# Kernel optimization log

Measured on AMD Instinct MI355X. Metric: run time of the kernel, lower is better.

## Reference

```python
import math
import jax, jax.numpy as jnp
from jax import lax

D_MODEL = 1024
BATCH = 8
SEQ = 2048
DEPTH = 4

CHUNK = 64
Q_BLOCK = 128
N_MEM = 256
EPS = 1e-6
F32 = jnp.float32

GLA_HEADS = 4
GLA_DK = 32
GLA_DV = 64
GLA_GATE_RANK = 16
GLA_GATE_TAU = 16.0
GLA_QK = GLA_HEADS * GLA_DK
GLA_V = GLA_HEADS * GLA_DV
S5_GROUPS = 16
S5_GROUP_CH = 16
S5_STATE = 64
S5_WIDTH = S5_GROUPS * S5_GROUP_CH
S5_DT_MIN = 1e-3
S5_DT_MAX = 1e-1
FOX_HEADS = 8
FOX_DH = 64
FOX_W = FOX_HEADS * FOX_DH
XA_HEADS = 4
XA_DH = D_MODEL // XA_HEADS
D_FF = 2816
N_BRANCH = 3
IN_SIZES = (GLA_QK, GLA_QK, GLA_V, GLA_V, GLA_GATE_RANK, S5_WIDTH, FOX_W, FOX_W, FOX_W, FOX_HEADS, N_BRANCH * D_MODEL)
D_IN = GLA_QK + GLA_QK + GLA_V + GLA_V + GLA_GATE_RANK + S5_WIDTH + 3 * FOX_W + FOX_HEADS + N_BRANCH * D_MODEL


def rms_norm(x, g):
    xf = x.astype(F32)
    y = xf * lax.rsqrt(jnp.mean(xf * xf, axis=-1, keepdims=True) + EPS)
    return (y * g.astype(F32)).astype(x.dtype)


def swiglu(h, w_gu, w_down):
    gate, up = jnp.split(h @ w_gu, 2, axis=-1)
    return (jax.nn.silu(gate) * up) @ w_down


def split_cols(p, sizes):
    outs, off = [], 0
    for s in sizes:
        outs.append(p[..., off:off + s])
        off += s
    return outs


def gla_chunked(q, k, v, log_a):
    b, l, h, dk = q.shape
    dv = v.shape[-1]
    n = l // CHUNK

    def to_chunks(t):
        return t.astype(F32).reshape(b, n, CHUNK, h, t.shape[-1]).transpose(0, 3, 1, 2, 4)

    qc = to_chunks(q) * (dk ** -0.5)
    kc = to_chunks(k)
    vc = to_chunks(v)
    g = jnp.cumsum(to_chunks(log_a), axis=3)
    g_last = g[:, :, :, -1:, :]
    eg, ieg = jnp.exp(g), jnp.exp(-g)
    q_fwd = qc * eg
    a_fwd = jnp.einsum('bhnid,bhnjd->bhnij', q_fwd, kc * ieg)
    a_bwd = jnp.einsum('bhnid,bhnjd->bhnij', qc * ieg, kc * eg)
    lower = jnp.tril(jnp.ones((CHUNK, CHUNK), dtype=bool))
    attn = jnp.where(lower, a_fwd, a_bwd)
    o_intra = jnp.einsum('bhnij,bhnje->bhnie', attn, vc)
    ds = jnp.einsum('bhncd,bhnce->nbhde', kc * jnp.exp(g_last - g), vc)
    decay = jnp.exp(g_last[:, :, :, 0, :]).transpose(2, 0, 1, 3)

    def step(s, inp):
        d, dsn = inp
        return d[..., None] * s + dsn, s

    _, s_prev = lax.scan(step, jnp.zeros((b, h, dk, dv), F32), (decay, ds))
    o_inter = jnp.einsum('bhncd,nbhde->bhnce', q_fwd, s_prev)
    o = (o_intra + o_inter).transpose(0, 2, 3, 1, 4).reshape(b, l, h, dv)
    return o.astype(v.dtype)


def s5_ssm(u, a_re, a_im, log_dt, b_re, b_im, c_re, c_im, d_skip):
    bsz, l, _ = u.shape
    uf = u.astype(F32).reshape(bsz, l, S5_GROUPS, S5_GROUP_CH)
    lam_re = jnp.minimum(a_re.astype(F32), -1e-4)
    lam_im = a_im.astype(F32)
    dt = jnp.exp(log_dt.astype(F32))[:, None]
    mag = jnp.exp(lam_re * dt)
    ab_re = mag * jnp.cos(lam_im * dt)
    ab_im = mag * jnp.sin(lam_im * dt)
    den = lam_re * lam_re + lam_im * lam_im
    z_re = ((ab_re - 1.0) * lam_re + ab_im * lam_im) / den
    z_im = (ab_im * lam_re - (ab_re - 1.0) * lam_im) / den
    br, bi = b_re.astype(F32), b_im.astype(F32)
    bb_re = z_re[..., None] * br - z_im[..., None] * bi
    bb_im = z_re[..., None] * bi + z_im[..., None] * br
    bu_re = jnp.einsum('gph,blgh->blgp', bb_re, uf)
    bu_im = jnp.einsum('gph,blgh->blgp', bb_im, uf)

    def combine(e1, e2):
        a1r, a1i, b1r, b1i = e1
        a2r, a2i, b2r, b2i = e2
        return (a2r * a1r - a2i * a1i, a2r * a1i + a2i * a1r,
                a2r * b1r - a2i * b1i + b2r, a2r * b1i + a2i * b1r + b2i)

    shp = bu_re.shape
    _, _, x_re, x_im = lax.associative_scan(
        combine, (jnp.broadcast_to(ab_re, shp), jnp.broadcast_to(ab_im, shp), bu_re, bu_im), axis=1)
    y = (jnp.einsum('ghp,blgp->blgh', c_re.astype(F32), x_re)
         - jnp.einsum('ghp,blgp->blgh', c_im.astype(F32), x_im))
    y = y + d_skip.astype(F32).reshape(S5_GROUPS, S5_GROUP_CH) * uf
    return y.reshape(bsz, l, S5_WIDTH).astype(u.dtype)


def forgetting_attention(q, k, v, log_f):
    b, l, h, dh = q.shape
    fcum = jnp.cumsum(log_f, axis=1).transpose(0, 2, 1)
    qh, kh, vh = (t.transpose(0, 2, 1, 3) for t in (q, k, v))
    scale = dh ** -0.5
    neg = jnp.finfo(F32).min
    outs = []
    for i in range(l // Q_BLOCK):
        s0, s1 = i * Q_BLOCK, (i + 1) * Q_BLOCK
        logits = (jnp.einsum('bhqd,bhkd->bhqk', qh[:, :, s0:s1], kh[:, :, :s1]).astype(F32) * scale
                  + fcum[:, :, s0:s1, None] - fcum[:, :, None, :s1])
        mask = (s0 + jnp.arange(Q_BLOCK))[:, None] >= jnp.arange(s1)[None, :]
        p = jax.nn.softmax(jnp.where(mask, logits, neg), axis=-1)
        outs.append(jnp.einsum('bhqk,bhkd->bhqd', p.astype(vh.dtype), vh[:, :, :s1]))
    o = jnp.concatenate(outs, axis=2)
    return o.transpose(0, 2, 1, 3).reshape(b, l, h * dh)


def hybrid_mixer(h, w_in, gla_gate_w, gla_gate_b, gla_norm_g, w_gla_up,
                 s5_a_re, s5_a_im, s5_log_dt, s5_b_re, s5_b_im, s5_c_re, s5_c_im, s5_d,
                 s5_glu_w, s5_glu_b, w_s5_up, fox_f_b, w_fox_up, w_mix_out):
    b, l, _ = h.shape
    (gq, gk, gv, gr, gdown, su, fq, fk, fv, ff, gates) = split_cols(h @ w_in, IN_SIZES)
    log_a = jax.nn.log_sigmoid((gdown @ gla_gate_w + gla_gate_b).astype(F32)) / GLA_GATE_TAU
    o = gla_chunked(gq.reshape(b, l, GLA_HEADS, GLA_DK), gk.reshape(b, l, GLA_HEADS, GLA_DK),
                    gv.reshape(b, l, GLA_HEADS, GLA_DV), log_a.reshape(b, l, GLA_HEADS, GLA_DK))
    o = rms_norm(o, gla_norm_g.reshape(GLA_HEADS, GLA_DV)).reshape(b, l, GLA_V)
    gla_out = (o * jax.nn.silu(gr)) @ w_gla_up
    y = jax.nn.gelu(s5_ssm(su, s5_a_re, s5_a_im, s5_log_dt, s5_b_re, s5_b_im, s5_c_re, s5_c_im, s5_d))
    s5_out = (y * jax.nn.sigmoid(y @ s5_glu_w + s5_glu_b)) @ w_s5_up
    log_f = jax.nn.log_sigmoid(ff.astype(F32) + fox_f_b.astype(F32))
    fo = forgetting_attention(fq.reshape(b, l, FOX_HEADS, FOX_DH), fk.reshape(b, l, FOX_HEADS, FOX_DH),
                              fv.reshape(b, l, FOX_HEADS, FOX_DH), log_f)
    fox_out = fo @ w_fox_up
    g = jax.nn.sigmoid(gates.reshape(b, l, N_BRANCH, D_MODEL))
    mix = g[:, :, 0] * gla_out + g[:, :, 1] * s5_out + g[:, :, 2] * fox_out
    return mix @ w_mix_out


def memory_cross_attention(h, mem_n, w_q, w_kv, w_o):
    b, l, _ = h.shape
    m = mem_n.shape[1]
    q = (h @ w_q).reshape(b, l, XA_HEADS, XA_DH)
    k, v = jnp.split(mem_n @ w_kv, 2, axis=-1)
    k = k.reshape(b, m, XA_HEADS, XA_DH)
    v = v.reshape(b, m, XA_HEADS, XA_DH)
    logits = jnp.einsum('blhd,bmhd->bhlm', q, k).astype(F32) * (XA_DH ** -0.5)
    p = jax.nn.softmax(logits, axis=-1)
    o = jnp.einsum('bhlm,bmhd->blhd', p.astype(v.dtype), v).reshape(b, l, D_MODEL)
    return o @ w_o


def _normal(key, shape, scale):
    return jax.random.normal(key, shape, F32) * scale


def _gain(key, shape):
    return 1.0 + 0.02 * jax.random.normal(key, shape, F32)


def setup_inputs(seed: int = 0) -> dict:
    key = jax.random.key(seed)
    ks = list(jax.random.split(key, 48))
    L, D, P, G, HC = DEPTH, D_MODEL, S5_STATE, S5_GROUPS, S5_GROUP_CH
    inp = {}
    inp['x'] = _normal(ks[0], (BATCH, SEQ, D), 1.0)
    inp['mem'] = _normal(ks[1], (BATCH, N_MEM, D), 1.0)
    inp['ffn1_pre_g'] = _gain(ks[2], (L, D))
    inp['ffn1_w_gu'] = _normal(ks[3], (L, D, 2 * D_FF), D ** -0.5)
    inp['ffn1_w_down'] = _normal(ks[4], (L, D_FF, D), D_FF ** -0.5)
    inp['ffn1_post_g'] = _gain(ks[5], (L, D))
    inp['mix_pre_g'] = _gain(ks[6], (L, D))
    inp['w_in'] = _normal(ks[7], (L, D, D_IN), D ** -0.5)
    inp['gla_gate_w'] = _normal(ks[8], (L, GLA_GATE_RANK, GLA_QK), GLA_GATE_RANK ** -0.5)
    inp['gla_gate_b'] = _normal(ks[9], (L, GLA_QK), 0.1)
    inp['gla_norm_g'] = _gain(ks[10], (L, GLA_V))
    inp['w_gla_up'] = _normal(ks[11], (L, GLA_V, D), GLA_V ** -0.5)
    inp['s5_a_re'] = -0.5 + _normal(ks[12], (L, G, P), 0.01)
    inp['s5_a_im'] = jnp.pi * jnp.arange(P, dtype=F32) + _normal(ks[13], (L, G, P), 0.01)
    inp['s5_log_dt'] = jax.random.uniform(ks[14], (L, G), F32, math.log(S5_DT_MIN), math.log(S5_DT_MAX))
    inp['s5_b_re'] = _normal(ks[15], (L, G, P, HC), (HC ** -0.5) * math.sqrt(0.5))
    inp['s5_b_im'] = _normal(ks[16], (L, G, P, HC), (HC ** -0.5) * math.sqrt(0.5))
    inp['s5_c_re'] = _normal(ks[17], (L, G, HC, P), (P ** -0.5) * math.sqrt(0.5))
    inp['s5_c_im'] = _normal(ks[18], (L, G, HC, P), (P ** -0.5) * math.sqrt(0.5))
    inp['s5_d'] = _normal(ks[19], (L, S5_WIDTH), 1.0)
    inp['s5_glu_w'] = _normal(ks[20], (L, S5_WIDTH, S5_WIDTH), S5_WIDTH ** -0.5)
    inp['s5_glu_b'] = _normal(ks[21], (L, S5_WIDTH), 0.01)
    inp['w_s5_up'] = _normal(ks[22], (L, S5_WIDTH, D), S5_WIDTH ** -0.5)
    inp['fox_f_b'] = 2.0 + _normal(ks[23], (L, FOX_HEADS), 0.1)
    inp['w_fox_up'] = _normal(ks[24], (L, FOX_W, D), FOX_W ** -0.5)
    inp['w_mix_out'] = _normal(ks[25], (L, D, D), D ** -0.5)
    inp['mix_post_g'] = _gain(ks[26], (L, D))
    inp['xa_pre_g'] = _gain(ks[27], (L, D))
    inp['xa_mem_g'] = _gain(ks[28], (L, D))
    inp['xa_w_q'] = _normal(ks[29], (L, D, D), D ** -0.5)
    inp['xa_w_kv'] = _normal(ks[30], (L, D, 2 * D), D ** -0.5)
    inp['xa_w_o'] = _normal(ks[31], (L, D, D), D ** -0.5)
    inp['xa_post_g'] = _gain(ks[32], (L, D))
    inp['ffn2_pre_g'] = _gain(ks[33], (L, D))
    inp['ffn2_w_gu'] = _normal(ks[34], (L, D, 2 * D_FF), D ** -0.5)
    inp['ffn2_w_down'] = _normal(ks[35], (L, D_FF, D), D_FF ** -0.5)
    inp['ffn2_post_g'] = _gain(ks[36], (L, D))
    return inp


def reference(x, mem, ffn1_pre_g, ffn1_w_gu, ffn1_w_down, ffn1_post_g,
              mix_pre_g, w_in, gla_gate_w, gla_gate_b, gla_norm_g, w_gla_up,
              s5_a_re, s5_a_im, s5_log_dt, s5_b_re, s5_b_im, s5_c_re, s5_c_im, s5_d,
              s5_glu_w, s5_glu_b, w_s5_up, fox_f_b, w_fox_up, w_mix_out, mix_post_g,
              xa_pre_g, xa_mem_g, xa_w_q, xa_w_kv, xa_w_o, xa_post_g,
              ffn2_pre_g, ffn2_w_gu, ffn2_w_down, ffn2_post_g):
    for l in range(DEPTH):
        h = rms_norm(x, ffn1_pre_g[l])
        x = x + 0.5 * rms_norm(swiglu(h, ffn1_w_gu[l], ffn1_w_down[l]), ffn1_post_g[l])
        h = rms_norm(x, mix_pre_g[l])
# ... rest of the reference not shown
```

## Files before the change

kernel.hip:

```cpp
#include <hip/hip_runtime.h>
#include <hip/hip_cooperative_groups.h>
#include <cstdio>
#include <cstdint>
namespace cg = cooperative_groups;
namespace pg8 {
#define PG8_LAS __attribute__((address_space(3)))
typedef unsigned short bf16_t;
typedef short bf16x8 __attribute__((ext_vector_type(8)));
typedef float f32x4 __attribute__((ext_vector_type(4)));
typedef unsigned u32x4 __attribute__((ext_vector_type(4)));
constexpr int BM = 256, BK = 64, HALF = 128, HTB = HALF * BK * 2  , STAGE_BYTES = 8 * HTB, NXCD = 8, WGM = 8;

__host__ __device__ __forceinline__ int lds_byte(int r, int c) { const int st = (r >> 4) * 2 + (c >> 5), rr = r & 15, cc = c & 31, ob = rr * 64 + cc * 2; return st * 1024 + (ob ^ (((ob >> 9) & 1) << 5)); }
__host__ __device__ __forceinline__ void stage_rc(int b, int& R, int& C) { const int st = b / 1024, sb = b % 1024, swz = sb ^ (((sb >> 9) & 1) << 5); R = (st >> 1) * 16 + swz / 64; C = (st & 1) * 32 + (swz % 64) / 2; }
__host__ __device__ __forceinline__ int perm32(int rho) { const int n = rho >> 4, i = rho & 15; return 8 * (i >> 2) + 4 * n + (i & 3); }

struct Unit { int pm, pn; };
struct Gemm { const bf16_t* A; const bf16_t* Bt; int M, N, K; };

struct StaticOrder {
    int nM, nN, nwg, G, c;
    __host__ __device__ void init(int M, int N, int G_, int c_) { nM = M / BM; nN = N / BM; nwg = nM * nN; G = G_; c = c_; }
    __host__ __device__ bool next(int i, Unit& u) const {
        const long L = (long)i * G + c; if (L >= nwg) return false;
// ... 188 lines not shown
    if constexpr (!ALIGN_EPI) { if (wr == 0) PG8_BAR; }
    PG8_BAR;
    if constexpr (Epi::AFTER_DRAIN) { E.fused(acc, cur, wr, wc, fr, fq, lds, wid, lane); S.done(cur); }
#undef PG8_SA
#undef PG8_SB
#undef PG8_STAGE
#undef PG8_LDA
#undef PG8_LDB
#undef PG8_MMA
#undef PG8_WAIT_V
#undef PG8_WAIT_L
#undef PG8_BAR
#undef PG8_SCHED
}
}
#ifndef EN_S5A
#define EN_S5A 1
#endif
#ifndef EN_GLAA
#define EN_GLAA 1
#endif
#ifndef EN_FOX
#define EN_FOX 1
#endif
#ifndef EN_S5C
#define EN_S5C 1
#endif
#ifndef EN_GLAC
#define EN_GLAC 1
#endif
// ... 106 lines not shown
        ABAR[idx] = make_float2(abr, abi);
        float pr = abr, pi = abi;
#pragma unroll
        for (int s = 0; s < 6; ++s) { const float nr = pr * pr - pi * pi, ni = 2.0f * pr * pi; pr = nr; pi = ni; }
        A64[idx] = make_float2(pr, pi);
        for (int h = 0; h < 16; ++h) { const float br = b_re[idx * 16 + h], bi = b_im[idx * 16 + h]; BBAR[idx * 16 + h] = make_float2(zr * br - zi * bi, zr * bi + zi * br); }
    }
    for (int idx = gtid; idx < 32768; idx += GT) {
        const int j = idx & 7, ln = (idx >> 3) & 63, ks = (idx >> 9) & 3, g = idx >> 11;
        const int k = 32 * ks + 8 * (ln >> 4) + j, h = ln & 15;
        const float v = k < 64 ? c_re[(g * 16 + h) * 64 + k] : -c_im[(g * 16 + h) * 64 + (k - 64)];
        CMAT[idx] = (bf16)f2bf(v);
    }
}
template <bool HASY, bool HASX, bool HASH>
__device__ __forceinline__ void rowop(const float* xin, float* xout, const float* Y, const float* postg, float coef, const float* preg, bf16* H, int nrows, int gw, int NGW, int lane) {
    for (int m = gw; m < nrows; m += NGW) {
        const f32x4* xr = (const f32x4*)(xin + (size_t)m * DM) + lane;
        f32x4 v[4];
#pragma unroll
        for (int j = 0; j < 4; ++j) v[j] = xr[64 * j];
        if (HASY) {
            const f32x4* yr = (const f32x4*)(Y + (size_t)m * DM) + lane; f32x4 y[4]; float s = 0.f;
#pragma unroll
            for (int j = 0; j < 4; ++j) { y[j] = yr[64 * j]; s += (y[j].x * y[j].x + y[j].y * y[j].y) + (y[j].z * y[j].z + y[j].w * y[j].w); }
            const float r = coef / sqrtf(wave_sum(s) * (1.0f / DM) + EPS);
#pragma unroll
            for (int j = 0; j < 4; ++j) { const f32x4 g = ((const f32x4*)postg)[lane + 64 * j]; v[j] += y[j] * g * r; }
        }
        if (HASX) { f32x4* xo = (f32x4*)(xout + (size_t)m * DM) + lane;
#pragma unroll
            for (int j = 0; j < 4; ++j) xo[64 * j] = v[j]; }
        if (HASH) {
            float s2 = 0.f;
#pragma unroll
            for (int j = 0; j < 4; ++j) s2 += (v[j].x * v[j].x + v[j].y * v[j].y) + (v[j].z * v[j].z + v[j].w * v[j].w);
            const float r2 = 1.0f / sqrtf(wave_sum(s2) * (1.0f / DM) + EPS);
            v2u* ho = (v2u*)(H + (size_t)m * DM) + lane;
#pragma unroll
            for (int j = 0; j < 4; ++j) { const f32x4 g = ((const f32x4*)preg)[lane + 64 * j]; v2u w; w.x = pk2(v[j].x * r2 * g.x, v[j].y * r2 * g.y); w.y = pk2(v[j].z * r2 * g.z, v[j].w * r2 * g.w); ho[64 * j] = w; }
// ... 136 lines not shown
    const int b = unit >> 5, n = unit & 31, row0 = b * SEQ + n * 64;
    const bf16* P = (const bf16*)(ws + WS_P);
    const float2* ABAR = (const float2*)(ws + WS_S5P + S5P_ABAR); const float2* A64 = (const float2*)(ws + WS_S5P + S5P_A64);
    const float2* BBAR = (const float2*)(ws + WS_S5P + S5P_BBAR); const bf16* CMAT = (const bf16*)(ws + WS_S5P + S5P_CMAT);
    const float* L = (const float*)(ws + WS_S5L);
    bf16* Xs = (bf16*)(lds + wave * 8704);
    float* us = (float*)(lds + 69632 + wave * 4096);
    bf16* Ys = (bf16*)(lds + 102400);
    __syncthreads();
    for (int gi = 0; gi < 2; ++gi) {
        const int g = 2 * wave + gi;
        LDS_WAIT();
        s5_load_u(P, row0, g, us, lane);
        float xr = 0.f, xi = 0.f;
        { const float2 a64 = A64[g * 64 + lane]; const float* Lb = L + (size_t)((b * 16 + g) * 32) * 128 + lane;
          for (int m = 0; m < n; ++m) { const float lr = Lb[m * 128], lim = Lb[m * 128 + 64]; const float nr = a64.x * xr - a64.y * xi + lr, ni = a64.x * xi + a64.y * xr + lim; xr = nr; xi = ni; } }
        float bre[16], bim[16];
#pragma unroll
        for (int h = 0; h < 16; ++h) { const float2 v = BBAR[(g * 64 + lane) * 16 + h]; bre[h] = v.x; bim[h] = v.y; }
        const float2 ab = ABAR[g * 64 + lane];
        bf16x8 cfr[4];
#pragma unroll
        for (int ks = 0; ks < 4; ++ks) cfr[ks] = *(const bf16x8*)(CMAT + ((size_t)((g * 4 + ks) * 64 + lane)) * 8);
        const float dsk = tab[19][l * 256 + g * 16 + li];
        for (int half = 0; half < 2; ++half) {
            for (int tt = 0; tt < 32; ++tt) { const int t = half * 32 + tt; float bur, bui; s5_bu(us, t, bre, bim, bur, bui);
                const float nr = ab.x * xr - ab.y * xi + bur, ni = ab.x * xi + ab.y * xr + bui; xr = nr; xi = ni;
                Xs[tt * 136 + lane] = (bf16)f2bf(xr); Xs[tt * 136 + 64 + lane] = (bf16)f2bf(xi); }
            LDS_WAIT();
#pragma unroll
            for (int rb = 0; rb < 2; ++rb) { f32x4 acc = (f32x4){0.f, 0.f, 0.f, 0.f};
// ... 33 lines not shown
    const int t = tid >> 3, c8 = tid & 7;
    const bf16* prow = P + (size_t)(row0 + t) * LDP;
    if (need_q) { const v2u w = *(const v2u*)(prow + PC_GQ + h * 32 + 4 * c8); float* d = s.QF + t * 33 + 4 * c8; d[0] = bflo(w.x); d[1] = bfhi(w.x); d[2] = bflo(w.y); d[3] = bfhi(w.y); }
    { const v2u w = *(const v2u*)(prow + PC_GK + h * 32 + 4 * c8); float* d = s.KI + t * 33 + 4 * c8; d[0] = bflo(w.x); d[1] = bfhi(w.x); d[2] = bflo(w.y); d[3] = bfhi(w.y); }
    { const v4u w = *(const v4u*)(prow + PC_GV + h * 64 + 8 * c8); f32x4* d = (f32x4*)(s.V + t * 64 + 8 * c8); d[0] = (f32x4){bflo(w.x), bfhi(w.x), bflo(w.y), bfhi(w.y)}; d[1] = (f32x4){bflo(w.z), bfhi(w.z), bflo(w.w), bfhi(w.w)}; }
    if (tid < 128) { const int tt = tid >> 1, hf = tid & 1; const v4u w = *(const v4u*)(P + (size_t)(row0 + tt) * LDP + PC_GD + 8 * hf); float* d = s.GD + tt * 16 + 8 * hf;
        d[0] = bflo(w.x); d[1] = bfhi(w.x); d[2] = bflo(w.y); d[3] = bfhi(w.y); d[4] = bflo(w.z); d[5] = bfhi(w.z); d[6] = bflo(w.w); d[7] = bfhi(w.w); }
    __syncthreads();
    const float* gw = tab[8] + l * 2048; const float* gbias = tab[9] + l * 128;
#pragma unroll
    for (int i = 0; i < 4; ++i) { const int d = 4 * c8 + i; float z = gbias[h * 32 + d];
#pragma unroll
        for (int r = 0; r < 16; ++r) z += s.GD[t * 16 + r] * gw[r * 128 + h * 32 + d];
        s.G[t * 33 + d] = logsig(z) * (1.0f / 16.0f); }
    __syncthreads();
    if (tid < 32) { float run = 0.f; for (int tt = 0; tt < 64; ++tt) { run += s.G[tt * 33 + tid]; s.G[tt * 33 + tid] = run; } }
    __syncthreads();
}
__device__ __forceinline__ void gla_passA(unsigned char* ws, const float* const* tab, int l, char* lds, int unit, int tid) {
    const GlaLds s = gla_lds(lds);
    const int b = unit >> 5, n = unit & 31, row0 = b * SEQ + n * 64;
    float* DS = (float*)(ws + WS_DS); float* DEC = (float*)(ws + WS_DEC);
    __syncthreads();
    for (int h = 0; h < 4; ++h) {
        gla_load(ws, tab, l, s, row0, h, tid, false);
        { const int t = tid >> 3, c8 = tid & 7;
#pragma unroll
          for (int i = 0; i < 4; ++i) { const int d = 4 * c8 + i; s.KI[t * 33 + d] *= expf(s.G[63 * 33 + d] - s.G[t * 33 + d]); } }
        __syncthreads();
        { const int d = tid >> 4, e0 = 4 * (tid & 15); f32x4 acc = (f32x4){0.f, 0.f, 0.f, 0.f};
          for (int c = 0; c < 64; ++c) acc += s.KI[c * 33 + d] * *(const f32x4*)(s.V + c * 64 + e0);
// ... 14 lines not shown
        gla_load(ws, tab, l, s, row0, h, tid, true);
        { const int t = tid >> 3, c8 = tid & 7;
#pragma unroll
          for (int i = 0; i < 4; ++i) { const int d = 4 * c8 + i; const float g = s.G[t * 33 + d]; const float eg = expf(g), ieg = expf(-g);
              const float q = s.QF[t * 33 + d] * 0.17677669529663687f, k = s.KI[t * 33 + d];
              s.QF[t * 33 + d] = q * eg; s.QI[t * 33 + d] = q * ieg; s.KI[t * 33 + d] = k * ieg; s.KE[t * 33 + d] = k * eg; } }
        __syncthreads();
        { const int i = tid >> 3, jb = tid & 7;
#pragma unroll
          for (int jj = 0; jj < 8; ++jj) { const int j = jb + 8 * jj; const float* qa = (j <= i) ? s.QF : s.QI; const float* kb = (j <= i) ? s.KI : s.KE; float dot = 0.f;
#pragma unroll
              for (int d = 0; d < 32; ++d) dot += qa[i * 33 + d] * kb[j * 33 + d];
              s.AT[i * 65 + j] = dot; } }
        { const int idx4 = tid * 4, d = idx4 >> 6; f32x4 S = (f32x4){0.f, 0.f, 0.f, 0.f};
          const float* base = DS + (size_t)((b * 4 + h) * 32) * 2048 + idx4; const float* decb = DEC + (size_t)((b * 4 + h) * 32) * 32 + d;
          for (int m = 0; m < n; ++m) { const float dd = decb[m * 32]; const f32x4 v = *(const f32x4*)(base + (size_t)m * 2048); S = S * dd + v; }
          *(f32x4*)(s.SP + idx4) = S; }
        __syncthreads();
        { const int i = tid >> 3, e0 = 8 * (tid & 7); f32x4 a0 = (f32x4){0.f, 0.f, 0.f, 0.f}, a1 = a0;
          for (int j = 0; j < 64; ++j) { const float a = s.AT[i * 65 + j]; a0 += a * *(const f32x4*)(s.V + j * 64 + e0); a1 += a * *(const f32x4*)(s.V + j * 64 + e0 + 4); }
          for (int d = 0; d < 32; ++d) { const float a = s.QF[i * 33 + d]; a0 += a * *(const f32x4*)(s.SP + d * 64 + e0); a1 += a * *(const f32x4*)(s.SP + d * 64 + e0 + 4); }
          float ss = (a0[0] * a0[0] + a0[1] * a0[1]) + (a0[2] * a0[2] + a0[3] * a0[3]) + (a1[0] * a1[0] + a1[1] * a1[1]) + (a1[2] * a1[2] + a1[3] * a1[3]);
          ss += __shfl_xor(ss, 1); ss += __shfl_xor(ss, 2); ss += __shfl_xor(ss, 4);
          const float r = 1.0f / sqrtf(ss * (1.0f / 64.0f) + EPS);
          const v4u gr = *(const v4u*)(P + (size_t)(row0 + i) * LDP + PC_GR + h * 64 + e0);
          const float grv[8] = {bflo(gr.x), bfhi(gr.x), bflo(gr.y), bfhi(gr.y), bflo(gr.z), bfhi(gr.z), bflo(gr.w), bfhi(gr.w)};
          float o[8];
#pragma unroll
          for (int k = 0; k < 8; ++k) { const float v = (k < 4 ? a0[k & 3] : a1[k & 3]) * r * gn[h * 64 + e0 + k]; const float gg = grv[k]; o[k] = v * gg * sigmoidf_(gg); }
          v4u w; w.x = pk2(o[0], o[1]); w.y = pk2(o[2], o[3]); w.z = pk2(o[4], o[5]); w.w = pk2(o[6], o[7]);
          *(v4u*)(BRG + (size_t)(row0 + i) * 256 + h * 64 + e0) = w; }
        __syncthreads();
    }
}

__device__ __forceinline__ void gsync(unsigned char* wsb, unsigned G, int wave_s) {
    unsigned char* wl_ = wsb; asm volatile("" : "+s"(wl_)); unsigned* ctr = (unsigned*)(wl_ + 1024);
    int ln_; asm volatile("v_mbcnt_lo_u32_b32 %0, -1, 0\n\tv_mbcnt_hi_u32_b32 %0, -1, %0" : "=v"(ln_));
    const bool leader = (wave_s == 0) && (ln_ == 0);
    asm volatile("s_waitcnt vmcnt(0)" ::: "memory");
    __syncthreads();
    if (leader) {
        __builtin_amdgcn_fence(__ATOMIC_RELEASE, "agent");
        asm volatile("s_waitcnt vmcnt(0)" ::: "memory");
        const unsigned old = __hip_atomic_fetch_add(ctr, 1u, __ATOMIC_RELAXED, __HIP_MEMORY_SCOPE_AGENT);
        const unsigned want = (old | (G - 1u)) + 1u;
        while (__hip_atomic_load(ctr, __ATOMIC_RELAXED, __HIP_MEMORY_SCOPE_AGENT) < want) __builtin_amdgcn_s_sleep(2);
        __builtin_amdgcn_fence(__ATOMIC_ACQUIRE, "agent");
        asm volatile("s_waitcnt vmcnt(0)" ::: "memory");
    }
// ... 6 lines not shown
    cg::grid_group grid = cg::this_grid();
    constexpr int G = 256; const int bid = blockIdx.x;
    const int wave_s = __builtin_amdgcn_readfirstlane(threadIdx.x >> 6);
    const int NGW = G * NWAVES;
#define TIDS() int tid; { int ln_; asm volatile("v_mbcnt_lo_u32_b32 %0, -1, 0\n\tv_mbcnt_hi_u32_b32 %0, -1, %0" : "=v"(ln_)); tid = wave_s * 64 + ln_; } const int lane = tid & 63, wave = __builtin_amdgcn_readfirstlane(tid >> 6), gw = bid * NWAVES + wave; (void)lane; (void)gw
    if (threadIdx.x < 38) ((const float**)p.ws)[threadIdx.x] = threadIdx.x < 37 ? p.in[threadIdx.x] : (const float*)p.out;
    if (bid == 0 && threadIdx.x >= 64 && threadIdx.x < 128) ((unsigned*)(p.ws + 1024))[threadIdx.x - 64] = 0u;
    grid.sync();
#define PTRS() unsigned char* ws = p.ws; asm volatile("" : "+s"(ws)); const float* const* tab = (const float* const*)ws; (void)tab
#define GSYNC() gsync(p.ws, 256u, wave_s)
#define Wb ((bf16*)(ws + WS_W))
#define P ((bf16*)(ws + WS_P))
#define ACT ((bf16*)(ws + WS_P))
#define H ((bf16*)(ws + WS_H))
#define Y ((float*)(ws + WS_Y))
#define BRG ((bf16*)(ws + WS_BRG))
#define BRS ((bf16*)(ws + WS_BRS))
#define BRF ((bf16*)(ws + WS_BRF))
#define MIXB ((bf16*)(ws + WS_MIXB))
#define Qb ((bf16*)(ws + WS_Q))
#define XO ((bf16*)(ws + WS_XO))
#define KV ((bf16*)(ws + WS_KV))
#define MEMN ((bf16*)(ws + WS_MEMN))
#define X ((float*)tab[37])

#define GEMM(EpiT, epi, Ap, Bp, Mv, Nv, Kv) do { pg8::Gemm g_{(const pg8::bf16_t*)(Ap), (const pg8::bf16_t*)(Bp), (Mv), (Nv), (Kv)}; int bid_ = bid; const int G_ = G; asm volatile("" : "+s"(bid_)); pg8::StaticOrder S_; S_.init((Mv), (Nv), G_, bid_); \
        TIDS(); pg8::gemm_phase<EpiT, pg8::StaticOrder, true, true>(ldsg, g_, S_, epi, tid); __syncthreads(); } while (0)

    { PTRS(); TIDS();
#if EN_CONV
      convert_weights(ws, tab, 0, lds, gw, NGW, wave, lane);
      s5_prep(ws, tab, 0, bid * NTHR + tid, G * NTHR);
#endif
      rowop<false, false, true>(tab[1], nullptr, nullptr, nullptr, 0.f, tab[28], MEMN, MMEM, gw, NGW, lane);
      rowop<false, true, true>(tab[0], X, nullptr, nullptr, 0.f, tab[2], H, MTOK, gw, NGW, lane); }
    GSYNC();

    for (int l = 0; l < DEPTH; ++l) {
        { PTRS(); pg8::EpiSwiGLU e{ACT, DFF}; GEMM(pg8::EpiSwiGLU, e, H, Wb + WO_GU1, MTOK, 5632, 1024); }
        GSYNC();
        { PTRS(); pg8::EpiF32 e{Y, DM}; GEMM(pg8::EpiF32, e, ACT, Wb + WO_DOWN1, MTOK, 1024, DFF); }
        GSYNC();
        { PTRS(); TIDS(); rowop<true, true, true>(X, X, Y, tab[5] + l * DM, 0.5f, tab[6] + l * DM, H, MTOK, gw, NGW, lane); }
        GSYNC();
        { PTRS(); pg8::EpiBf16 e{P, LDP}; GEMM(pg8::EpiBf16, e, H, Wb + WO_IN, MTOK, LDP, 1024); }
        { PTRS(); pg8::EpiBf16 e{KV, 2048}; GEMM(pg8::EpiBf16, e, MEMN, Wb + WO_KV, MMEM, 2048, 1024); }
        GSYNC();
#if EN_S5A
        { PTRS(); TIDS(); s5_passA(ws, tab, lds, gw, NGW, wave, lane); }
#endif
#if EN_GLAA
        { PTRS(); TIDS(); for (int u = bid; u < 256; u += G) gla_passA(ws, tab, l, lds, u, tid); }
#endif
#if EN_FOX
        { PTRS(); TIDS();
          for (int pr = bid; pr < 512; pr += G) {
            const int bh = pr >> 3, pp = pr & 7, b = bh >> 3, h = bh & 7;
            float* Fc = (float*)(lds + 24576); float* red = (float*)(lds + 24576 + 8192);
            __syncthreads();
            fox_cumsum(P, b, h, tab[23][l * 8 + h], Fc, red, tid);
            for (int hf = 0; hf < 2; ++hf) { const int qb = hf ? 15 - pp : pp;
                const size_t rq = (size_t)(b * SEQ + qb * 128);
                attn_unit<64, true>(lds, P + rq * LDP + PC_FQ + h * 64, LDP, P + (size_t)(b * SEQ) * LDP + PC_FK + h * 64, LDP, P + (size_t)(b * SEQ) * LDP + PC_FV + h * 64, LDP,
                                    BRF + rq * 512 + h * 64, 512, qb * 128, 2 * qb + 2, Fc, 0.125f, tid); }
          } }
#endif
        GSYNC();
#if EN_S5C
        { PTRS(); TIDS(); for (int u = bid; u < 256; u += G) s5_passC(ws, tab, l, lds, u, tid); }
#endif
#if EN_GLAC
        { PTRS(); TIDS(); for (int u = bid; u < 256; u += G) gla_passC(ws, tab, l, lds, u, tid); }
#endif
        GSYNC();
        { PTRS(); pg8::EpiMerge<0> e{Y, MIXB, P + PC_GATE, LDP}; GEMM(pg8::EpiMerge<0>, e, BRG, Wb + WO_GLAUP, MTOK, 1024, 256); }
        { PTRS(); pg8::EpiMerge<1> e{Y, MIXB, P + PC_GATE + 1024, LDP}; GEMM(pg8::EpiMerge<1>, e, BRS, Wb + WO_S5UP, MTOK, 1024, 256); }
        { PTRS(); pg8::EpiMerge<2> e{Y, MIXB, P + PC_GATE + 2048, LDP}; GEMM(pg8::EpiMerge<2>, e, BRF, Wb + WO_FOXUP, MTOK, 1024, 512); }
        GSYNC();
        { PTRS(); pg8::EpiF32 e{Y, DM}; GEMM(pg8::EpiF32, e, MIXB, Wb + WO_MIXOUT, MTOK, 1024, 1024); }
        GSYNC();
        { PTRS(); TIDS(); rowop<true, true, true>(X, X, Y, tab[26] + l * DM, 1.0f, tab[27] + l * DM, H, MTOK, gw, NGW, lane); }
        GSYNC();
        { PTRS(); pg8::EpiBf16 e{Qb, DM}; GEMM(pg8::EpiBf16, e, H, Wb + WO_Q, MTOK, 1024, 1024); }
        GSYNC();
#if EN_XA
        { PTRS(); TIDS();
          for (int u = bid; u < 512; u += G) { const int qb = u & 15, hd = (u >> 4) & 3, b = u >> 6;
            const size_t rq = (size_t)(b * SEQ + qb * 128);
            attn_unit<256, false>(lds, Qb + rq * DM + hd * 256, DM, KV + (size_t)(b * NMEM) * 2048 + hd * 256, 2048, KV + (size_t)(b * NMEM) * 2048 + 1024 + hd * 256, 2048,
                                  XO + rq * DM + hd * 256, DM, 0, 4, nullptr, 0.0625f, tid); } }
#endif
        GSYNC();
        { PTRS(); pg8::EpiF32 e{Y, DM}; GEMM(pg8::EpiF32, e, XO, Wb + WO_O, MTOK, 1024, 1024); }
        GSYNC();
        { PTRS(); TIDS(); rowop<true, true, true>(X, X, Y, tab[32] + l * DM, 1.0f, tab[33] + l * DM, H, MTOK, gw, NGW, lane); }
        GSYNC();
        { PTRS(); pg8::EpiSwiGLU e{ACT, DFF}; GEMM(pg8::EpiSwiGLU, e, H, Wb + WO_GU2, MTOK, 5632, 1024); }
        GSYNC();
        { PTRS(); pg8::EpiF32 e{Y, DM}; GEMM(pg8::EpiF32, e, ACT, Wb + WO_DOWN2, MTOK, 1024, DFF); }
        GSYNC();
        if (l + 1 < DEPTH) {
            { PTRS(); TIDS(); rowop<true, true, true>(X, X, Y, tab[36] + l * DM, 0.5f, tab[2] + (l + 1) * DM, H, MTOK, gw, NGW, lane); }
            __syncthreads();
            { PTRS(); TIDS();
#if EN_CONV
              convert_weights(ws, tab, l + 1, lds, gw, NGW, wave, lane);
              s5_prep(ws, tab, l + 1, bid * NTHR + tid, G * NTHR);
#endif
              rowop<false, false, true>(tab[1], nullptr, nullptr, nullptr, 0.f, tab[28] + (l + 1) * DM, MEMN, MMEM, gw, NGW, lane); }
            GSYNC();
        } else {
            { PTRS(); TIDS(); rowop<true, true, false>(X, X, Y, tab[36] + l * DM, 0.5f, nullptr, nullptr, MTOK, gw, NGW, lane); }
        }
    }
}

extern "C" void kernel_launch(void* const* d_in, const int* in_sizes, int n_in, void* d_out, int out_size, void* d_ws, size_t ws_size, hipStream_t stream) {
    static int grid = 0;
    if (grid == 0) {
        if (n_in != 37 || out_size != MTOK * DM || ws_size < WS_END) { fprintf(stderr, "kernel_launch: unexpected shapes (n_in %d out %d ws %zu need %zu)\n", n_in, out_size, ws_size, (size_t)WS_END); grid = -1; return; }
        int dev = 0, cus = 0, per_cu = 0;
        hipGetDevice(&dev); hipDeviceGetAttribute(&cus, hipDeviceAttributeMultiprocessorCount, dev);
        if (hipFuncSetAttribute((const void*)fwd_mega, hipFuncAttributeMaxDynamicSharedMemorySize, LDS_BYTES) != hipSuccess) { fprintf(stderr, "kernel_launch: hipFuncSetAttribute failed\n"); grid = -1; return; }
        hipOccupancyMaxActiveBlocksPerMultiprocessor(&per_cu, (const void*)fwd_mega, NTHR, LDS_BYTES);
        (void)hipGetLastError();
        if (per_cu < 1) { fprintf(stderr, "kernel_launch: occupancy query says %d blocks/CU\n", per_cu); }
        if (cus < 256) { fprintf(stderr, "kernel_launch: needs 256 CUs, device has %d\n", cus); grid = -1; return; }
// ... 11 lines not shown
```

Baseline: 8.033 ms.

## Store residual branch outputs in bf16, add MFMA GLA pass C, batch recurrent loads

The residual-branch GEMM outputs (FFN down, mixer out, cross-attn out) are now written as bf16 instead of f32, and rowop reads them back as bf16. This halves the traffic on the Y buffer at the cost of extra rounding before the RMSNorm. GLA pass C is replaced by a version that builds the chunk attention matrix and output with MFMA instructions and processes two heads in parallel per block. The S5 and GLA cross-chunk state recurrences load eight entries at a time, and the cumulative gate sum uses an unrolled register scan. Repetition macros for profiling are also added, defaulting to single execution.

```diff
diff --git a/kernel.hip b/kernel.hip
--- a/kernel.hip
+++ b/kernel.hip
@@ -226,6 +226,36 @@
 #undef PG8_SCHED
 }
 }
+#ifndef REP_S5A
+#define REP_S5A 1
+#endif
+#ifndef REP_GLAA
+#define REP_GLAA 1
+#endif
+#ifndef REP_FOX
+#define REP_FOX 1
+#endif
+#ifndef REP_S5C
+#define REP_S5C 1
+#endif
+#ifndef REP_GLAC
+#define REP_GLAC 1
+#endif
+#ifndef REP_MIXA
+#define REP_MIXA 1
+#endif
+#ifndef REP_MIXC
+#define REP_MIXC 1
+#endif
+#ifndef REP_XA
+#define REP_XA 1
+#endif
+#ifndef REP_CONV
+#define REP_CONV 1
+#endif
+#ifndef REP_ROW
+#define REP_ROW 0
+#endif
 #ifndef EN_S5A
 #define EN_S5A 1
 #endif
@@ -362,16 +392,16 @@
     }
 }
 template <bool HASY, bool HASX, bool HASH>
-__device__ __forceinline__ void rowop(const float* xin, float* xout, const float* Y, const float* postg, float coef, const float* preg, bf16* H, int nrows, int gw, int NGW, int lane) {
+__device__ __forceinline__ void rowop(const float* xin, float* xout, const bf16* Y, const float* postg, float coef, const float* preg, bf16* H, int nrows, int gw, int NGW, int lane) {
     for (int m = gw; m < nrows; m += NGW) {
         const f32x4* xr = (const f32x4*)(xin + (size_t)m * DM) + lane;
         f32x4 v[4];
 #pragma unroll
         for (int j = 0; j < 4; ++j) v[j] = xr[64 * j];
         if (HASY) {
-            const f32x4* yr = (const f32x4*)(Y + (size_t)m * DM) + lane; f32x4 y[4]; float s = 0.f;
-#pragma unroll
-            for (int j = 0; j < 4; ++j) { y[j] = yr[64 * j]; s += (y[j].x * y[j].x + y[j].y * y[j].y) + (y[j].z * y[j].z + y[j].w * y[j].w); }
+            const v2u* yr = (const v2u*)(Y + (size_t)m * DM) + lane; f32x4 y[4]; float s = 0.f;
+#pragma unroll
+            for (int j = 0; j < 4; ++j) { const v2u w = yr[64 * j]; y[j] = (f32x4){bflo(w.x), bfhi(w.x), bflo(w.y), bfhi(w.y)}; s += (y[j].x * y[j].x + y[j].y * y[j].y) + (y[j].z * y[j].z + y[j].w * y[j].w); }
             const float r = coef / sqrtf(wave_sum(s) * (1.0f / DM) + EPS);
 #pragma unroll
             for (int j = 0; j < 4; ++j) { const f32x4 g = ((const f32x4*)postg)[lane + 64 * j]; v[j] += y[j] * g * r; }
@@ -538,7 +568,11 @@
         s5_load_u(P, row0, g, us, lane);
         float xr = 0.f, xi = 0.f;
         { const float2 a64 = A64[g * 64 + lane]; const float* Lb = L + (size_t)((b * 16 + g) * 32) * 128 + lane;
-          for (int m = 0; m < n; ++m) { const float lr = Lb[m * 128], lim = Lb[m * 128 + 64]; const float nr = a64.x * xr - a64.y * xi + lr, ni = a64.x * xi + a64.y * xr + lim; xr = nr; xi = ni; } }
+          for (int m0 = 0; m0 < n; m0 += 8) { float lr[8], lim[8];
+#pragma unroll
+              for (int j = 0; j < 8; ++j) { const bool ok = (m0 + j) < n; const int mi = ok ? (m0 + j) : 0; lr[j] = Lb[mi * 128]; lim[j] = Lb[mi * 128 + 64]; if (!ok) { lr[j] = __builtin_nanf(""); } }
+#pragma unroll
+              for (int j = 0; j < 8; ++j) { if (lr[j] == lr[j]) { const float nr = a64.x * xr - a64.y * xi + lr[j], ni = a64.x * xi + a64.y * xr + lim[j]; xr = nr; xi = ni; } } } }
         float bre[16], bim[16];
 #pragma unroll
         for (int h = 0; h < 16; ++h) { const float2 v = BBAR[(g * 64 + lane) * 16 + h]; bre[h] = v.x; bim[h] = v.y; }
@@ -602,7 +636,13 @@
         for (int r = 0; r < 16; ++r) z += s.GD[t * 16 + r] * gw[r * 128 + h * 32 + d];
         s.G[t * 33 + d] = logsig(z) * (1.0f / 16.0f); }
     __syncthreads();
-    if (tid < 32) { float run = 0.f; for (int tt = 0; tt < 64; ++tt) { run += s.G[tt * 33 + tid]; s.G[tt * 33 + tid] = run; } }
+    if (tid < 32) { float v[64];
+#pragma unroll
+        for (int tt = 0; tt < 64; ++tt) v[tt] = s.G[tt * 33 + tid];
+#pragma unroll
+        for (int tt = 1; tt < 64; ++tt) v[tt] += v[tt - 1];
+#pragma unroll
+        for (int tt = 0; tt < 64; ++tt) s.G[tt * 33 + tid] = v[tt]; }
     __syncthreads();
 }
 __device__ __forceinline__ void gla_passA(unsigned char* ws, const float* const* tab, int l, char* lds, int unit, int tid) {
@@ -647,7 +687,12 @@
               s.AT[i * 65 + j] = dot; } }
         { const int idx4 = tid * 4, d = idx4 >> 6; f32x4 S = (f32x4){0.f, 0.f, 0.f, 0.f};
           const float* base = DS + (size_t)((b * 4 + h) * 32) * 2048 + idx4; const float* decb = DEC + (size_t)((b * 4 + h) * 32) * 32 + d;
-          for (int m = 0; m < n; ++m) { const float dd = decb[m * 32]; const f32x4 v = *(const f32x4*)(base + (size_t)m * 2048); S = S * dd + v; }
+          for (int m0 = 0; m0 < n; m0 += 8) { f32x4 v[8]; float dd[8];
+#pragma unroll
+              for (int j = 0; j < 8; ++j) { const bool ok = (m0 + j) < n; const int mi = ok ? (m0 + j) : 0; v[j] = *(const f32x4*)(base + (size_t)mi * 2048); dd[j] = decb[mi * 32];
+                  if (!ok) { v[j] = (f32x4){0.f, 0.f, 0.f, 0.f}; dd[j] = 1.0f; } }
+#pragma unroll
+              for (int j = 0; j < 8; ++j) S = S * dd[j] + v[j]; }
           *(f32x4*)(s.SP + idx4) = S; }
         __syncthreads();
         { const int i = tid >> 3, e0 = 8 * (tid & 7); f32x4 a0 = (f32x4){0.f, 0.f, 0.f, 0.f}, a1 = a0;
@@ -667,6 +712,96 @@
     }
 }
 
+__device__ __forceinline__ void gla_passC_mfma(unsigned char* ws, const float* const* tab, int l, char* lds, int unit, int tid) {
+    const int b = unit >> 5, n = unit & 31, row0 = b * SEQ + n * 64;
+    const float* DS = (const float*)(ws + WS_DS); const float* DEC = (const float*)(ws + WS_DEC);
+    const bf16* P = (const bf16*)(ws + WS_P); bf16* BRG = (bf16*)(ws + WS_BRG);
+    const float* gn = tab[10] + l * 256; const float* gw = tab[8] + l * 2048; const float* gbias = tab[9] + l * 128;
+    const int lane = tid & 63, wave = tid >> 6, li = lane & 15, qd = lane >> 4;
+    const int slot = tid >> 8, st = tid & 255, t = st >> 2, c4 = st & 3, wr = wave & 3;
+    char* sb = lds + slot * 52480;
+    bf16* QFb = (bf16*)sb; bf16* QIb = QFb + 2560; bf16* KIb = QIb + 2560; bf16* KEb = KIb + 2560;
+    bf16* Vt = (bf16*)(sb + 20480); bf16* ATb = (bf16*)(sb + 29696); bf16* SPt = (bf16*)(sb + 38912); float* Gs = (float*)(sb + 44032);
+    float* GD = (float*)(lds + 104960);
+    __syncthreads();
+    if (tid < 128) { const int tt = tid >> 1, hf = tid & 1; const v4u w = *(const v4u*)(P + (size_t)(row0 + tt) * LDP + PC_GD + 8 * hf); float* d = GD + tt * 16 + 8 * hf;
+        d[0] = bflo(w.x); d[1] = bfhi(w.x); d[2] = bflo(w.y); d[3] = bfhi(w.y); d[4] = bflo(w.z); d[5] = bfhi(w.z); d[6] = bflo(w.w); d[7] = bfhi(w.w); }
+    for (int hp = 0; hp < 2; ++hp) {
+        const int h = 2 * hp + slot;
+        const bf16* prow = P + (size_t)(row0 + t) * LDP;
+        const v4u qw = *(const v4u*)(prow + PC_GQ + h * 32 + 8 * c4);
+        const v4u kw = *(const v4u*)(prow + PC_GK + h * 32 + 8 * c4);
+        { const v4u v0 = *(const v4u*)(prow + PC_GV + h * 64 + 16 * c4), v1 = *(const v4u*)(prow + PC_GV + h * 64 + 16 * c4 + 8);
+          bf16* vt = Vt + (16 * c4) * 72 + t;
+          vt[0 * 72] = (bf16)(v0.x & 0xffffu); vt[1 * 72] = (bf16)(v0.x >> 16); vt[2 * 72] = (bf16)(v0.y & 0xffffu); vt[3 * 72] = (bf16)(v0.y >> 16);
+          vt[4 * 72] = (bf16)(v0.z & 0xffffu); vt[5 * 72] = (bf16)(v0.z >> 16); vt[6 * 72] = (bf16)(v0.w & 0xffffu); vt[7 * 72] = (bf16)(v0.w >> 16);
+          vt[8 * 72] = (bf16)(v1.x & 0xffffu); vt[9 * 72] = (bf16)(v1.x >> 16); vt[10 * 72] = (bf16)(v1.y & 0xffffu); vt[11 * 72] = (bf16)(v1.y >> 16);
+          vt[12 * 72] = (bf16)(v1.z & 0xffffu); vt[13 * 72] = (bf16)(v1.z >> 16); vt[14 * 72] = (bf16)(v1.w & 0xffffu); vt[15 * 72] = (bf16)(v1.w >> 16); }
+        __syncthreads();
+#pragma unroll
+        for (int i = 0; i < 8; ++i) { const int d = 8 * c4 + i; float z = gbias[h * 32 + d];
+#pragma unroll
+            for (int r = 0; r < 16; ++r) z += GD[t * 16 + r] * gw[r * 128 + h * 32 + d];
+            Gs[t * 33 + d] = logsig(z) * (1.0f / 16.0f); }
+        __syncthreads();
+        if (st < 32) { float v[64];
+#pragma unroll
+            for (int tt = 0; tt < 64; ++tt) v[tt] = Gs[tt * 33 + st];
+#pragma unroll
+            for (int tt = 1; tt < 64; ++tt) v[tt] += v[tt - 1];
+#pragma unroll
+            for (int tt = 0; tt < 64; ++tt) Gs[tt * 33 + st] = v[tt]; }
+        __syncthreads();
+        { const float qv[8] = {bflo(qw.x), bfhi(qw.x), bflo(qw.y), bfhi(qw.y), bflo(qw.z), bfhi(qw.z), bflo(qw.w), bfhi(qw.w)};
+          const float kv[8] = {bflo(kw.x), bfhi(kw.x), bflo(kw.y), bfhi(kw.y), bflo(kw.z), bfhi(kw.z), bflo(kw.w), bfhi(kw.w)};
+          float qf[8], qi[8], ki[8], ke[8];
+#pragma unroll
+          for (int i = 0; i < 8; ++i) { const float g = Gs[t * 33 + 8 * c4 + i]; const float eg = expf(g), ieg = expf(-g); const float q = qv[i] * 0.17677669529663687f;
+              qf[i] = q * eg; qi[i] = q * ieg; ki[i] = kv[i] * ieg; ke[i] = kv[i] * eg; }
+          v4u w;
+          w.x = pk2(qf[0], qf[1]); w.y = pk2(qf[2], qf[3]); w.z = pk2(qf[4], qf[5]); w.w = pk2(qf[6], qf[7]); *(v4u*)(QFb + t * 40 + 8 * c4) = w;
+          w.x = pk2(qi[0], qi[1]); w.y = pk2(qi[2], qi[3]); w.z = pk2(qi[4], qi[5]); w.w = pk2(qi[6], qi[7]); *(v4u*)(QIb + t * 40 + 8 * c4) = w;
+          w.x = pk2(ki[0], ki[1]); w.y = pk2(ki[2], ki[3]); w.z = pk2(ki[4], ki[5]); w.w = pk2(ki[6], ki[7]); *(v4u*)(KIb + t * 40 + 8 * c4) = w;
+          w.x = pk2(ke[0], ke[1]); w.y = pk2(ke[2], ke[3]); w.z = pk2(ke[4], ke[5]); w.w = pk2(ke[6], ke[7]); *(v4u*)(KEb + t * 40 + 8 * c4) = w; }
+        { const int idx8 = st * 8, d = idx8 >> 6, e0 = idx8 & 63; f32x4 S0 = (f32x4){0.f, 0.f, 0.f, 0.f}, S1 = S0;
+          const float* base = DS + (size_t)((b * 4 + h) * 32) * 2048 + idx8; const float* decb = DEC + (size_t)((b * 4 + h) * 32) * 32 + d;
+          for (int m0 = 0; m0 < n; m0 += 4) { f32x4 va[4], vb[4]; float dd[4];
+#pragma unroll
+              for (int j = 0; j < 4; ++j) { const bool ok = (m0 + j) < n; const int mi = ok ? (m0 + j) : 0; va[j] = *(const f32x4*)(base + (size_t)mi * 2048); vb[j] = *(const f32x4*)(base + (size_t)mi * 2048 + 4); dd[j] = decb[mi * 32];
+                  if (!ok) { va[j] = (f32x4){0.f, 0.f, 0.f, 0.f}; vb[j] = va[j]; dd[j] = 1.0f; } }
+#pragma unroll
+              for (int j = 0; j < 4; ++j) { S0 = S0 * dd[j] + va[j]; S1 = S1 * dd[j] + vb[j]; } }
+#pragma unroll
+          for (int i = 0; i < 4; ++i) { SPt[(e0 + i) * 40 + d] = (bf16)f2bf(S0[i]); SPt[(e0 + 4 + i) * 40 + d] = (bf16)f2bf(S1[i]); } }
+        __syncthreads();
+        { const bf16x8 aqf = *(const bf16x8*)(QFb + (16 * wr + li) * 40 + 8 * qd), aqi = *(const bf16x8*)(QIb + (16 * wr + li) * 40 + 8 * qd);
+#pragma unroll
+          for (int cb = 0; cb < 4; ++cb) { const bf16x8 bki = *(const bf16x8*)(KIb + (16 * cb + li) * 40 + 8 * qd), bke = *(const bf16x8*)(KEb + (16 * cb + li) * 40 + 8 * qd);
+              const f32x4 z4 = (f32x4){0.f, 0.f, 0.f, 0.f};
+              const f32x4 af = __builtin_amdgcn_mfma_f32_16x16x32_bf16(aqf, bki, z4, 0, 0, 0), ab = __builtin_amdgcn_mfma_f32_16x16x32_bf16(aqi, bke, z4, 0, 0, 0);
+#pragma unroll
+              for (int r = 0; r < 4; ++r) { const int i = 16 * wr + 4 * qd + r, j = 16 * cb + li; ATb[i * 72 + j] = (bf16)f2bf(j <= i ? af[r] : ab[r]); } }
+          LDS_WAIT();
+          f32x4 oa[4];
+#pragma unroll
+          for (int cb = 0; cb < 4; ++cb) { oa[cb] = (f32x4){0.f, 0.f, 0.f, 0.f};
+#pragma unroll
+              for (int ks = 0; ks < 2; ++ks) { const bf16x8 a = *(const bf16x8*)(ATb + (16 * wr + li) * 72 + 32 * ks + 8 * qd), bv = *(const bf16x8*)(Vt + (16 * cb + li) * 72 + 32 * ks + 8 * qd);
+                  oa[cb] = __builtin_amdgcn_mfma_f32_16x16x32_bf16(a, bv, oa[cb], 0, 0, 0); }
+              const bf16x8 bs = *(const bf16x8*)(SPt + (16 * cb + li) * 40 + 8 * qd);
+              oa[cb] = __builtin_amdgcn_mfma_f32_16x16x32_bf16(aqf, bs, oa[cb], 0, 0, 0); }
+#pragma unroll
+          for (int r = 0; r < 4; ++r) { float ss = (oa[0][r] * oa[0][r] + oa[1][r] * oa[1][r]) + (oa[2][r] * oa[2][r] + oa[3][r] * oa[3][r]);
+              ss += __shfl_xor(ss, 1); ss += __shfl_xor(ss, 2); ss += __shfl_xor(ss, 4); ss += __shfl_xor(ss, 8);
+              const float rs = 1.0f / sqrtf(ss * (1.0f / 64.0f) + EPS);
+              const int i = 16 * wr + 4 * qd + r;
+#pragma unroll
+              for (int cb = 0; cb < 4; ++cb) { const int e = 16 * cb + li; const float gg = bf2f(P[(size_t)(row0 + i) * LDP + PC_GR + h * 64 + e]);
+                  const float o = oa[cb][r] * rs * gn[h * 64 + e] * gg * sigmoidf_(gg);
+                  BRG[(size_t)(row0 + i) * 256 + h * 64 + e] = (bf16)f2bf(o); } } }
+        __syncthreads();
+    }
+}
 __device__ __forceinline__ void gsync(unsigned char* wsb, unsigned G, int wave_s) {
     unsigned char* wl_ = wsb; asm volatile("" : "+s"(wl_)); unsigned* ctr = (unsigned*)(wl_ + 1024);
     int ln_; asm volatile("v_mbcnt_lo_u32_b32 %0, -1, 0\n\tv_mbcnt_hi_u32_b32 %0, -1, %0" : "=v"(ln_));
@@ -703,6 +838,7 @@
 #define ACT ((bf16*)(ws + WS_P))
 #define H ((bf16*)(ws + WS_H))
 #define Y ((float*)(ws + WS_Y))
+#define YB ((bf16*)(ws + WS_Y))
 #define BRG ((bf16*)(ws + WS_BRG))
 #define BRS ((bf16*)(ws + WS_BRS))
 #define BRF ((bf16*)(ws + WS_BRF))
@@ -720,6 +856,9 @@
 #if EN_CONV
       convert_weights(ws, tab, 0, lds, gw, NGW, wave, lane);
       s5_prep(ws, tab, 0, bid * NTHR + tid, G * NTHR);
+#if REP_CONV > 1
+      convert_weights(ws, tab, 0, lds, gw, NGW, wave, lane);
+#endif
 #endif
       rowop<false, false, true>(tab[1], nullptr, nullptr, nullptr, 0.f, tab[28], MEMN, MMEM, gw, NGW, lane);
       rowop<false, true, true>(tab[0], X, nullptr, nullptr, 0.f, tab[2], H, MTOK, gw, NGW, lane); }
@@ -728,21 +867,25 @@
     for (int l = 0; l < DEPTH; ++l) {
         { PTRS(); pg8::EpiSwiGLU e{ACT, DFF}; GEMM(pg8::EpiSwiGLU, e, H, Wb + WO_GU1, MTOK, 5632, 1024); }
         GSYNC();
-        { PTRS(); pg8::EpiF32 e{Y, DM}; GEMM(pg8::EpiF32, e, ACT, Wb + WO_DOWN1, MTOK, 1024, DFF); }
-        GSYNC();
-        { PTRS(); TIDS(); rowop<true, true, true>(X, X, Y, tab[5] + l * DM, 0.5f, tab[6] + l * DM, H, MTOK, gw, NGW, lane); }
+        { PTRS(); pg8::EpiBf16 e{YB, DM}; GEMM(pg8::EpiBf16, e, ACT, Wb + WO_DOWN1, MTOK, 1024, DFF); }
+        GSYNC();
+        { PTRS(); TIDS(); rowop<true, true, true>(X, X, YB, tab[5] + l * DM, 0.5f, tab[6] + l * DM, H, MTOK, gw, NGW, lane); }
+#if REP_ROW
+        { PTRS(); TIDS(); rowop<true, true, true>(X, (float*)(ws + WS_P), YB, tab[5] + l * DM, 0.5f, tab[6] + l * DM, (bf16*)(ws + WS_P + 64 * MiB), MTOK, gw, NGW, lane); }
+#endif
         GSYNC();
         { PTRS(); pg8::EpiBf16 e{P, LDP}; GEMM(pg8::EpiBf16, e, H, Wb + WO_IN, MTOK, LDP, 1024); }
         { PTRS(); pg8::EpiBf16 e{KV, 2048}; GEMM(pg8::EpiBf16, e, MEMN, Wb + WO_KV, MMEM, 2048, 1024); }
         GSYNC();
+        for (int rep_ = 0; rep_ < REP_MIXA; ++rep_) {
 #if EN_S5A
-        { PTRS(); TIDS(); s5_passA(ws, tab, lds, gw, NGW, wave, lane); }
+        for (int r2_ = 0; r2_ < REP_S5A; ++r2_) { PTRS(); TIDS(); s5_passA(ws, tab, lds, gw, NGW, wave, lane); }
 #endif
 #if EN_GLAA
-        { PTRS(); TIDS(); for (int u = bid; u < 256; u += G) gla_passA(ws, tab, l, lds, u, tid); }
+        for (int r2_ = 0; r2_ < REP_GLAA; ++r2_) { PTRS(); TIDS(); for (int u = bid; u < 256; u += G) gla_passA(ws, tab, l, lds, u, tid); }
 #endif
 #if EN_FOX
-        { PTRS(); TIDS();
+        for (int r2_ = 0; r2_ < REP_FOX; ++r2_) { PTRS(); TIDS();
           for (int pr = bid; pr < 512; pr += G) {
             const int bh = pr >> 3, pp = pr & 7, b = bh >> 3, h = bh & 7;
             float* Fc = (float*)(lds + 24576); float* red = (float*)(lds + 24576 + 8192);
@@ -754,25 +897,32 @@
                                     BRF + rq * 512 + h * 64, 512, qb * 128, 2 * qb + 2, Fc, 0.125f, tid); }
           } }
 #endif
-        GSYNC();
+        }
+        GSYNC();
+        for (int rep_ = 0; rep_ < REP_MIXC; ++rep_) {
 #if EN_S5C
-        { PTRS(); TIDS(); for (int u = bid; u < 256; u += G) s5_passC(ws, tab, l, lds, u, tid); }
+        for (int r2_ = 0; r2_ < REP_S5C; ++r2_) { PTRS(); TIDS(); for (int u = bid; u < 256; u += G) s5_passC(ws, tab, l, lds, u, tid); }
 #endif
 #if EN_GLAC
-        { PTRS(); TIDS(); for (int u = bid; u < 256; u += G) gla_passC(ws, tab, l, lds, u, tid); }
-#endif
+        for (int r2_ = 0; r2_ < REP_GLAC; ++r2_) { PTRS(); TIDS(); for (int u = bid; u < 256; u += G) gla_passC_mfma(ws, tab, l, lds, u, tid); }
+#endif
+        }
         GSYNC();
         { PTRS(); pg8::EpiMerge<0> e{Y, MIXB, P + PC_GATE, LDP}; GEMM(pg8::EpiMerge<0>, e, BRG, Wb + WO_GLAUP, MTOK, 1024, 256); }
         { PTRS(); pg8::EpiMerge<1> e{Y, MIXB, P + PC_GATE + 1024, LDP}; GEMM(pg8::EpiMerge<1>, e, BRS, Wb + WO_S5UP, MTOK, 1024, 256); }
         { PTRS(); pg8::EpiMerge<2> e{Y, MIXB, P + PC_GATE + 2048, LDP}; GEMM(pg8::EpiMerge<2>, e, BRF, Wb + WO_FOXUP, MTOK, 1024, 512); }
         GSYNC();
-        { PTRS(); pg8::EpiF32 e{Y, DM}; GEMM(pg8::EpiF32, e, MIXB, Wb + WO_MIXOUT, MTOK, 1024, 1024); }
-        GSYNC();
-        { PTRS(); TIDS(); rowop<true, true, true>(X, X, Y, tab[26] + l * DM, 1.0f, tab[27] + l * DM, H, MTOK, gw, NGW, lane); }
+        { PTRS(); pg8::EpiBf16 e{YB, DM}; GEMM(pg8::EpiBf16, e, MIXB, Wb + WO_MIXOUT, MTOK, 1024, 1024); }
+        GSYNC();
+        { PTRS(); TIDS(); rowop<true, true, true>(X, X, YB, tab[26] + l * DM, 1.0f, tab[27] + l * DM, H, MTOK, gw, NGW, lane); }
+#if REP_ROW
+        { PTRS(); TIDS(); rowop<true, true, true>(X, (float*)(ws + WS_P), YB, tab[26] + l * DM, 1.0f, tab[27] + l * DM, (bf16*)(ws + WS_P + 64 * MiB), MTOK, gw, NGW, lane); }
+#endif
         GSYNC();
         { PTRS(); pg8::EpiBf16 e{Qb, DM}; GEMM(pg8::EpiBf16, e, H, Wb + WO_Q, MTOK, 1024, 1024); }
         GSYNC();
 #if EN_XA
+        for (int rep_ = 0; rep_ < REP_XA; ++rep_)
         { PTRS(); TIDS();
           for (int u = bid; u < 512; u += G) { const int qb = u & 15, hd = (u >> 4) & 3, b = u >> 6;
             const size_t rq = (size_t)(b * SEQ + qb * 128);
@@ -780,26 +930,35 @@
                                   XO + rq * DM + hd * 256, DM, 0, 4, nullptr, 0.0625f, tid); } }
 #endif
         GSYNC();
-        { PTRS(); pg8::EpiF32 e{Y, DM}; GEMM(pg8::EpiF32, e, XO, Wb + WO_O, MTOK, 1024, 1024); }
-        GSYNC();
-        { PTRS(); TIDS(); rowop<true, true, true>(X, X, Y, tab[32] + l * DM, 1.0f, tab[33] + l * DM, H, MTOK, gw, NGW, lane); }
+        { PTRS(); pg8::EpiBf16 e{YB, DM}; GEMM(pg8::EpiBf16, e, XO, Wb + WO_O, MTOK, 1024, 1024); }
+        GSYNC();
+        { PTRS(); TIDS(); rowop<true, true, true>(X, X, YB, tab[32] + l * DM, 1.0f, tab[33] + l * DM, H, MTOK, gw, NGW, lane); }
+#if REP_ROW
+        { PTRS(); TIDS(); rowop<true, true, true>(X, (float*)(ws + WS_P), YB, tab[32] + l * DM, 1.0f, tab[33] + l * DM, (bf16*)(ws + WS_P + 64 * MiB), MTOK, gw, NGW, lane); }
+#endif
         GSYNC();
         { PTRS(); pg8::EpiSwiGLU e{ACT, DFF}; GEMM(pg8::EpiSwiGLU, e, H, Wb + WO_GU2, MTOK, 5632, 1024); }
         GSYNC();
-        { PTRS(); pg8::EpiF32 e{Y, DM}; GEMM(pg8::EpiF32, e, ACT, Wb + WO_DOWN2, MTOK, 1024, DFF); }
+        { PTRS(); pg8::EpiBf16 e{YB, DM}; GEMM(pg8::EpiBf16, e, ACT, Wb + WO_DOWN2, MTOK, 1024, DFF); }
         GSYNC();
         if (l + 1 < DEPTH) {
-            { PTRS(); TIDS(); rowop<true, true, true>(X, X, Y, tab[36] + l * DM, 0.5f, tab[2] + (l + 1) * DM, H, MTOK, gw, NGW, lane); }
+            { PTRS(); TIDS(); rowop<true, true, true>(X, X, YB, tab[36] + l * DM, 0.5f, tab[2] + (l + 1) * DM, H, MTOK, gw, NGW, lane); }
+#if REP_ROW
+            { PTRS(); TIDS(); rowop<true, true, true>(X, (float*)(ws + WS_P), YB, tab[36] + l * DM, 0.5f, tab[2] + (l + 1) * DM, (bf16*)(ws + WS_P + 64 * MiB), MTOK, gw, NGW, lane); }
+#endif
             __syncthreads();
             { PTRS(); TIDS();
 #if EN_CONV
               convert_weights(ws, tab, l + 1, lds, gw, NGW, wave, lane);
               s5_prep(ws, tab, l + 1, bid * NTHR + tid, G * NTHR);
+#if REP_CONV > 1
+              convert_weights(ws, tab, l + 1, lds, gw, NGW, wave, lane);
+#endif
 #endif
               rowop<false, false, true>(tab[1], nullptr, nullptr, nullptr, 0.f, tab[28] + (l + 1) * DM, MEMN, MMEM, gw, NGW, lane); }
             GSYNC();
         } else {
-            { PTRS(); TIDS(); rowop<true, true, false>(X, X, Y, tab[36] + l * DM, 0.5f, nullptr, nullptr, MTOK, gw, NGW, lane); }
+            { PTRS(); TIDS(); rowop<true, true, false>(X, X, YB, tab[36] + l * DM, 0.5f, nullptr, nullptr, MTOK, gw, NGW, lane); }
         }
     }
 }
```

Measured after the change: 7.627 ms. 5.1% less time.
